# Performance work log

Measured on AMD Instinct MI355X. Metric: run time of the kernel, lower is better.

The kernel has to match this reference:

```python
import jax, jax.numpy as jnp
from jax import lax
import numpy as np

D_MODEL = 1024
BATCH = 4
SEQ = 4096
DEPTH = 1

GRID_W = 64
CTX_LEN = 256
D_MIX = D_MODEL
GDN_WIDTH = D_MIX // 2
GDN_HEADS = 4
GDN_DK = GDN_WIDTH // GDN_HEADS
GDN_DV = GDN_WIDTH // GDN_HEADS
GDN_CHUNK = 64
CONV_W = 4
CONV_PAD_L = 2
CONV_PAD_R = 1
LRU_WIDTH = D_MIX - GDN_WIDTH
LRU_BLOCKS = 8
LRU_BW = LRU_WIDTH // LRU_BLOCKS
LRU_C = 8.0
D_FF = 2816
N_MOD = 9
FFN_RESIDUAL = 0.5
EPS = 1e-6

OFF_Z = 3 * GDN_WIDTH
OFF_BA = 4 * GDN_WIDTH
OFF_RX = OFF_BA + 4 * GDN_HEADS
OFF_RG = OFF_RX + LRU_WIDTH
IN_COLS = OFF_RG + LRU_WIDTH


def rms_norm(x, g):
    xf = x.astype(jnp.float32)
    y = xf * lax.rsqrt(jnp.mean(xf * xf, axis=-1, keepdims=True) + EPS)
    return (y * g.astype(jnp.float32)).astype(x.dtype)


def modulate(h, shift, scale):
    return h * (1.0 + scale) + shift


def adaln(cvec, w_ada, b_ada):
    m = jax.nn.silu(cvec) @ w_ada + b_ada
    return jnp.split(m[:, None, :], N_MOD, axis=-1)


def ffn_sublayer(h, mods, g, w1, w3, w2):
    shift, scale, gate = mods
    u = modulate(rms_norm(h, g), shift, scale)
    return h + FFN_RESIDUAL * gate * ((jax.nn.silu(u @ w1) * (u @ w3)) @ w2)


def centred_dwconv(x, w, b=None):
    T = x.shape[1]
    xp = jnp.pad(x, ((0, 0), (CONV_PAD_L, CONV_PAD_R), (0, 0)))
    y = xp[:, 0:T] * w[0]
    for k in range(1, CONV_W):
        y = y + xp[:, k:k + T] * w[k]
    return y if b is None else y + b


def l2norm(t):
    return t * lax.rsqrt(jnp.sum(t * t, axis=-1, keepdims=True) + EPS)


def _ident(t):
    return t


def _flip(t):
    return jnp.flip(t, axis=1)


def to_column_major(t):
    B, T, C = t.shape
    rows = T // GRID_W
    return t.reshape(B, rows, GRID_W, C).transpose(0, 2, 1, 3).reshape(B, T, C)


def from_column_major(t):
    B, T, C = t.shape
    rows = T // GRID_W
    return t.reshape(B, GRID_W, rows, C).transpose(0, 2, 1, 3).reshape(B, T, C)


def gdn_chunk_scan(q, k, v, g, beta, s0, with_output):
    B, T, H, DK = q.shape
    DV = v.shape[-1]
    N = T // GDN_CHUNK

    def chunks(t):
        t = t.reshape((B, N, GDN_CHUNK, H) + t.shape[3:])
        return jnp.moveaxis(t, (1, 3), (0, 2))

    qc, kc, vc, gc, bc = chunks(q), chunks(k), chunks(v), chunks(g), chunks(beta)
    gcum = jnp.cumsum(gc, axis=-1)
    idx = jnp.arange(GDN_CHUNK)
    incl = idx[:, None] >= idx[None, :]
    strict = idx[:, None] > idx[None, :]
    diff = gcum[..., :, None] - gcum[..., None, :]
    decay = jnp.exp(jnp.where(incl, diff, -jnp.inf))
    kb = kc * bc[..., None]
    kk = jnp.einsum('nbhid,nbhjd->nbhij', kb, kc)
    a_mat = jnp.where(strict, kk * decay, 0.0) + jnp.eye(GDN_CHUNK, dtype=jnp.float32)
    rhs = jnp.concatenate([vc * bc[..., None], kb * jnp.exp(gcum)[..., None]], axis=-1)
    sol = lax.linalg.triangular_solve(a_mat, rhs, left_side=True, lower=True, unit_diagonal=True)
    u, w = sol[..., :DV], sol[..., DV:]

    if with_output:
        attn = jnp.where(incl, jnp.einsum('nbhid,nbhjd->nbhij', qc, kc) * decay, 0.0)

        def step_out(s, inp):
            q_n, k_n, u_n, w_n, g_n, attn_n = inp
            v_new = u_n - jnp.einsum('bhcd,bhde->bhce', w_n, s)
            g_last = g_n[..., -1:]
            out = (jnp.einsum('bhcd,bhde->bhce', q_n * jnp.exp(g_n)[..., None], s)
                   + jnp.einsum('bhij,bhje->bhie', attn_n, v_new))
            k_dec = k_n * jnp.exp(g_last - g_n)[..., None]
            s = s * jnp.exp(g_last)[..., None] + jnp.einsum('bhcd,bhce->bhde', k_dec, v_new)
            return s, out

        s_fin, out = lax.scan(step_out, s0, (qc, kc, u, w, gcum, attn))
        out = jnp.moveaxis(out, (0, 2), (1, 3)).reshape(B, T, H, DV)
        return out, s_fin

    def step_state(s, inp):
        k_n, u_n, w_n, g_n = inp
        v_new = u_n - jnp.einsum('bhcd,bhde->bhce', w_n, s)
        g_last = g_n[..., -1:]
        k_dec = k_n * jnp.exp(g_last - g_n)[..., None]
        s = s * jnp.exp(g_last)[..., None] + jnp.einsum('bhcd,bhce->bhde', k_dec, v_new)
        return s, None

    s_fin, _ = lax.scan(step_state, s0, (kc, u, w, gcum))
    return None, s_fin


def gdn_prepare(p, conv_w, a_log, dt_bias):
    B, T, _ = p.shape
    qkv = jax.nn.silu(centred_dwconv(p[..., :OFF_Z], conv_w)).astype(jnp.float32)
    q, k, v = jnp.split(qkv, 3, axis=-1)
    q = l2norm(q.reshape(B, T, GDN_HEADS, GDN_DK)) * (GDN_DK ** -0.5)
    k = l2norm(k.reshape(B, T, GDN_HEADS, GDN_DK))
    v = v.reshape(B, T, GDN_HEADS, GDN_DV)
    z = p[..., OFF_Z:OFF_BA]
    ba = p[..., OFF_BA:OFF_RX].astype(jnp.float32).reshape(B, T, 4, GDN_HEADS)
    beta = jax.nn.sigmoid(ba[:, :, 0:2])
    g = -jnp.exp(a_log.astype(jnp.float32)) * jax.nn.softplus(ba[:, :, 2:4] + dt_bias)
    return q, k, v, z, beta, g


def gdn_gated_norm(o, z, norm_w):
    B, T = o.shape[:2]
    zf = z.astype(jnp.float32).reshape(B, T, GDN_HEADS, GDN_DV)
    y = o * lax.rsqrt(jnp.mean(o * o, axis=-1, keepdims=True) + EPS) * norm_w.astype(jnp.float32) * jax.nn.silu(zf)
    return y.reshape(B, T, GDN_WIDTH)


def gdn_group(p_lat, p_ctx, conv_w, a_log, dt_bias, norm_w, with_ctx_out):
    q_l, k_l, v_l, z_l, beta_l, g_l = gdn_prepare(p_lat, conv_w, a_log, dt_bias)
    q_c, k_c, v_c, z_c, beta_c, g_c = gdn_prepare(p_ctx, conv_w, a_log, dt_bias)
    B = p_lat.shape[0]
    o_l, o_c = None, None
    for d in range(2):
        f = _flip if d else _ident
        s0 = jnp.zeros((B, GDN_HEADS, GDN_DK, GDN_DV), jnp.float32)
        oc, s_ctx = gdn_chunk_scan(f(q_c), f(k_c), f(v_c), f(g_c[:, :, d]), f(beta_c[:, :, d]), s0, with_ctx_out)
        ol, _ = gdn_chunk_scan(f(q_l), f(k_l), f(v_l), f(g_l[:, :, d]), f(beta_l[:, :, d]), s_ctx, True)
        o_l = f(ol) if o_l is None else o_l + f(ol)
        if with_ctx_out:
            o_c = f(oc) if o_c is None else o_c + f(oc)
    y_l = gdn_gated_norm(o_l, z_l, norm_w)
    y_c = gdn_gated_norm(o_c, z_c, norm_w) if with_ctx_out else None
    return y_l, y_c


def _lin_combine(e1, e2):
    a1, b1 = e1
    a2, b2 = e2
    return a1 * a2, a2 * b1 + b2


def rglru_scan(xs, w_gate, b_gate, lam, h0, reset_first):
    B, T, C = xs.shape
    xg = xs.reshape(B, T, LRU_BLOCKS, LRU_BW)
    gates = jax.nn.sigmoid(jnp.einsum('btnc,gncd->gbtnd', xg, w_gate.astype(jnp.float32)).reshape(2, B, T, C)
                           + b_gate.astype(jnp.float32)[:, None, None, :])
    r, i = gates[0], gates[1]
    log_a = -LRU_C * jax.nn.softplus(-lam.astype(jnp.float32)) * r
    a = jnp.exp(log_a)
    mult = jnp.sqrt(-jnp.expm1(2.0 * log_a))
    if reset_first:
        mult = mult.at[:, 0].set(1.0)
    b = mult * (i * xs)
    a_cum, h = lax.associative_scan(_lin_combine, (a, b), axis=1)
    return h + a_cum * h0[:, None, :]


def lru_group(p_lat, p_ctx, conv_w, conv_b, w_gate, b_gate, lam, with_ctx_out):
    x_l = centred_dwconv(to_column_major(p_lat[..., OFF_RX:OFF_RG]), conv_w, conv_b).astype(jnp.float32)
    x_c = centred_dwconv(p_ctx[..., OFF_RX:OFF_RG], conv_w, conv_b).astype(jnp.float32)
    B = p_lat.shape[0]
    h_l, h_c = None, None
    for d in range(2):
        f = _flip if d else _ident
        hc = rglru_scan(f(x_c), w_gate[d], b_gate[d], lam[d], jnp.zeros((B, LRU_WIDTH), jnp.float32), True)
        hl = rglru_scan(f(x_l), w_gate[d], b_gate[d], lam[d], hc[:, -1], False)
        h_l = f(hl) if h_l is None else h_l + f(hl)
        if with_ctx_out:
            h_c = f(hc) if h_c is None else h_c + f(hc)
    y_l = from_column_major(h_l) * jax.nn.gelu(p_lat[..., OFF_RG:].astype(jnp.float32))
    y_c = h_c * jax.nn.gelu(p_ctx[..., OFF_RG:].astype(jnp.float32)) if with_ctx_out else None
    return y_l, y_c


def token_mixing(p_lat, p_ctx, w_out, gdn_conv_w, gdn_a_log, gdn_dt_bias, gdn_norm_w,
                 lru_conv_w, lru_conv_b, lru_w_gate, lru_b_gate, lru_lambda, with_ctx_out):
    dt = p_lat.dtype
    a_l, a_c = gdn_group(p_lat, p_ctx, gdn_conv_w, gdn_a_log, gdn_dt_bias, gdn_norm_w, with_ctx_out)
    b_l, b_c = lru_group(p_lat, p_ctx, lru_conv_w, lru_conv_b, lru_w_gate, lru_b_gate, lru_lambda, with_ctx_out)
    y_l = jnp.concatenate([a_l, b_l], axis=-1).astype(dt) @ w_out
    y_c = jnp.concatenate([a_c, b_c], axis=-1).astype(dt) @ w_out if with_ctx_out else None
    return y_l, y_c


def setup_inputs(seed: int = 0) -> dict:
    key = jax.random.key(seed)
    ks = jax.random.split(key, 24)
    nrm = jax.random.normal
    f32 = jnp.float32
    x = nrm(ks[0], (BATCH, SEQ, D_MODEL), f32)
    c = nrm(ks[1], (BATCH, D_MODEL), f32)
    ctx = nrm(ks[2], (BATCH, CTX_LEN, D_MODEL), f32)
    c_ctx = nrm(ks[3], (D_MODEL,), f32)
    w_ada = nrm(ks[4], (DEPTH, D_MODEL, N_MOD * D_MODEL), f32) * (0.5 * D_MODEL ** -0.5)
    b_ada = nrm(ks[5], (DEPTH, N_MOD * D_MODEL), f32) * 0.01
    norm_g = 1.0 + 0.1 * nrm(ks[6], (DEPTH, 3, D_MODEL), f32)
    ffn_w1 = nrm(ks[7], (DEPTH, 2, D_MODEL, D_FF), f32) * D_MODEL ** -0.5
    ffn_w3 = nrm(ks[8], (DEPTH, 2, D_MODEL, D_FF), f32) * D_MODEL ** -0.5
    ffn_w2 = nrm(ks[9], (DEPTH, 2, D_FF, D_MODEL), f32) * D_FF ** -0.5
    w_in = nrm(ks[10], (DEPTH, D_MODEL, IN_COLS), f32) * D_MODEL ** -0.5
    w_out = nrm(ks[11], (DEPTH, D_MIX, D_MODEL), f32) * D_MIX ** -0.5
    gdn_conv_w = nrm(ks[12], (DEPTH, CONV_W, 3 * GDN_WIDTH), f32) * CONV_W ** -0.5
    gdn_a_log = jnp.log(jax.random.uniform(ks[13], (DEPTH, 2, GDN_HEADS), f32, 1.0, 16.0))
    dt = jnp.exp(jax.random.uniform(ks[14], (DEPTH, 2, GDN_HEADS), f32, np.log(1e-3), np.log(1e-1)))
    gdn_dt_bias = dt + jnp.log(-jnp.expm1(-dt))
    gdn_norm_w = 1.0 + 0.1 * nrm(ks[15], (DEPTH, GDN_DV), f32)
# ... rest of the reference not shown
```

## Files before the change

kernel.hip:

```cpp
#include <hip/hip_runtime.h>
#include <hip/hip_cooperative_groups.h>
#include <cstdio>
#include <cstdint>
namespace cg = cooperative_groups;

#ifndef ONE_LAUNCH
#define ONE_LAUNCH 1
#endif

#define LAS __attribute__((address_space(3)))
typedef unsigned short bf16_t;
typedef short bf16x8 __attribute__((ext_vector_type(8)));
typedef float f32x4 __attribute__((ext_vector_type(4)));
typedef float f32x2 __attribute__((ext_vector_type(2)));
typedef unsigned u32x4 __attribute__((ext_vector_type(4)));
typedef unsigned u32x2 __attribute__((ext_vector_type(2)));

constexpr int D = 1024, NB = 4, SEQ = 4096, CTXL = 256, FF = 2816;
constexpr int M_LAT = NB * SEQ, M_CTX = NB * CTXL, M_TOT = M_LAT + M_CTX;
constexpr int NMOD = 9 * D;
constexpr int IN_COLS = 3088, NIN = 3328;
constexpr int NCH = 68;
constexpr float EPS = 1e-6f;

constexpr size_t MiB = 1u << 20;
constexpr size_t WS_MODS = 1 * MiB, WS_BA = 2 * MiB, WS_GC = 4 * MiB, WS_LSUM = 5 * MiB, WS_LCAR = 7 * MiB + MiB / 2;
constexpr size_t WS_WOUT = 10 * MiB, WS_W1B = 12 * MiB, WS_W2B = 23 * MiB;
constexpr size_t WS_PA = 29 * MiB, WS_PB = 80 * MiB, WS_HID = 29 * MiB, WS_OF = 29 * MiB, WS_OB = 45 * MiB;
constexpr size_t WS_U = 131 * MiB, WS_W1A = 165 * MiB, WS_W2A = 176 * MiB, WS_WIN = 182 * MiB, WS_H1CTX = 189 * MiB;
constexpr size_t WS_QG = 131 * MiB, WS_KG = 148 * MiB, WS_WB = 165 * MiB, WS_UB = 199 * MiB, WS_ATT = 233 * MiB, WS_MIX = 131 * MiB;
constexpr size_t WS_END = 256 * MiB;
constexpr int LDS_BYTES = 147456;

__device__ __forceinline__ unsigned f2bf(float f) { unsigned u = __builtin_bit_cast(unsigned, f); return (u + 0x7fffu + ((u >> 16) & 1u)) >> 16; }
__device__ __forceinline__ unsigned pk2(float lo, float hi) { return f2bf(lo) | (f2bf(hi) << 16); }
__device__ __forceinline__ float bf2f(unsigned h) { return __builtin_bit_cast(float, h << 16); }
__device__ __forceinline__ float wave_sum(float v) {
#pragma unroll
    for (int o = 1; o < 64; o <<= 1) v += __shfl_xor(v, o);
    return v;
}
__device__ __forceinline__ float sigmoidf_(float x) { return 1.f / (1.f + __expf(-x)); }
__device__ __forceinline__ float siluf_(float x) { return x / (1.f + __expf(-x)); }
__device__ __forceinline__ float softplusf_(float x) { return x > 20.f ? x : log1pf(__expf(x)); }
__device__ __forceinline__ float geluf_(float x) { const float t = 0.7978845608f * (x + 0.044715f * x * x * x); return 0.5f * x * (1.f + tanhf(t)); }
#define LDS_WAIT() asm volatile("s_waitcnt lgkmcnt(0)" ::: "memory")

namespace pg8 {
constexpr int BM = 256, BK = 64, HALF = 128, HTB = HALF * BK * 2, NXCD = 8, WGM = 8;
__host__ __device__ __forceinline__ int lds_byte(int r, int c) { const int st = (r >> 4) * 2 + (c >> 5), rr = r & 15, cc = c & 31, ob = rr * 64 + cc * 2; return st * 1024 + (ob ^ (((ob >> 9) & 1) << 5)); }
__host__ __device__ __forceinline__ void stage_rc(int b, int& R, int& C) { const int st = b / 1024, sb = b % 1024, swz = sb ^ (((sb >> 9) & 1) << 5); R = (st >> 1) * 16 + swz / 64; C = (st & 1) * 32 + (swz % 64) / 2; }
struct Unit { int pm, pn; };
struct Gemm { const bf16_t* A; const bf16_t* Bt; int M, N, K; };
struct StaticOrder {
    int nM, nN, nwg, G, c;
    __device__ void init(int M, int N, int G_, int c_) { nM = M / BM; nN = N / BM; nwg = nM * nN; G = G_; c = c_; }
    __device__ bool next(int i, Unit& u) const {
        const long L = (long)i * G + c; if (L >= nwg) return false;
        int wgid = (int)L; { const int q = nwg / NXCD, r = nwg % NXCD, xcd = wgid % NXCD, off = wgid / NXCD; wgid = (xcd < r ? xcd * (q + 1) : r * (q + 1) + (xcd - r) * q) + off; }
        const int nig = WGM * nN, gid = wgid / nig, fm = gid * WGM, gsz = (nM - fm) < WGM ? (nM - fm) : WGM;
        u.pm = fm + ((wgid % nig) % gsz); u.pn = (wgid % nig) / gsz; return true;
    }
};
template <class Epi, bool ALIGN_EPI>
__device__ __forceinline__ void gemm_phase(LAS unsigned char* lds, const Gemm g, const StaticOrder& S, const Epi& E) {
    const int tid = threadIdx.x, wid = __builtin_amdgcn_readfirstlane(tid >> 6), lane = tid & 63, wr = wid >> 2, wc = wid & 3, fr = lane & 15, fq = lane >> 4;
    const int K = g.K, nt = K / BK;
    unsigned voffA[2];
#pragma unroll
    for (int i = 0; i < 2; ++i) { int R, C; stage_rc(tid * 16 + i * 8192, R, C); voffA[i] = (unsigned)(R * K + C) * 2u; }
    const size_t kstep = (size_t)(BK * 2);
    const size_t hstep = (size_t)HALF * K * 2;
    const size_t tstep = 2 * hstep;
    const unsigned ldsw = (unsigned)wid * 1024u;
    const int aoff = lds_byte(wr * 64 + fr, fq * 8), boff = lds_byte(wc * 32 + fr, fq * 8);
#define PG8_SA(b, h) (((b) * 2 + (h)) * HTB)
#define PG8_SB(b, h) ((4 + (b) * 2 + (h)) * HTB)
#define PG8_STAGE(bufoff, gbase, voff) do { _Pragma("unroll") for (int _i = 0; _i < 2; ++_i) \
        __builtin_amdgcn_global_load_lds((const unsigned*)((const char*)(gbase) + (voff)[_i]), (LAS unsigned*)(lds + (bufoff) + ldsw + _i * 8192), 16, 0, 0); } while (0)
#define PG8_LDA(dst, b, h) do { _Pragma("unroll") for (int m = 0; m < 4; ++m) _Pragma("unroll") for (int k = 0; k < 2; ++k) dst[m][k] = *(const LAS bf16x8*)(lds + PG8_SA(b, h) + aoff + m * 2048 + k * 1024); } while (0)
#define PG8_LDB(dst, b, h) do { _Pragma("unroll") for (int n = 0; n < 2; ++n) _Pragma("unroll") for (int k = 0; k < 2; ++k) dst[n][k] = *(const LAS bf16x8*)(lds + PG8_SB(b, h) + boff + n * 2048 + k * 1024); } while (0)
#define PG8_MMA(ai, bj, At, Bt) do { __builtin_amdgcn_s_setprio(1); _Pragma("unroll") for (int m = 0; m < 4; ++m) _Pragma("unroll") for (int n = 0; n < 2; ++n) _Pragma("unroll") for (int k = 0; k < 2; ++k) \
        acc[ai][bj][m][n] = __builtin_amdgcn_mfma_f32_16x16x32_bf16(Bt[n][k], At[m][k], acc[ai][bj][m][n], 0, 0, 0); __builtin_amdgcn_s_setprio(0); } while (0)
#define PG8_WAIT_V(n) asm volatile("s_waitcnt vmcnt(" #n ")" ::: "memory")
#define PG8_WAIT_L(n) asm volatile("s_waitcnt lgkmcnt(" #n ")" ::: "memory")
#define PG8_BAR __builtin_amdgcn_s_barrier()
#define PG8_SCHED __builtin_amdgcn_sched_barrier(0)
    Unit cur, nxt; int ui = 0;
    if (!S.next(0, cur)) return;
    f32x4 acc[2][2][4][2];
#pragma unroll
    for (int a = 0; a < 2; ++a)
#pragma unroll
        for (int b = 0; b < 2; ++b)
#pragma unroll
            for (int m = 0; m < 4; ++m)
#pragma unroll
                for (int n = 0; n < 2; ++n) acc[a][b][m][n] = (f32x4){0.f, 0.f, 0.f, 0.f};
    bf16x8 At[4][2], B0[2][2], B1[2][2];
    const char* cA = (const char*)g.A + (size_t)cur.pm * tstep; const char* cB = (const char*)g.Bt + (size_t)cur.pn * tstep;
    PG8_STAGE(PG8_SB(0, 0), cB, voffA); PG8_STAGE(PG8_SB(0, 1), cB + hstep, voffA); PG8_STAGE(PG8_SA(0, 0), cA, voffA); PG8_STAGE(PG8_SA(0, 1), cA + hstep, voffA);
    if (wr == 1) PG8_BAR;
    PG8_WAIT_V(2); PG8_BAR;
    PG8_STAGE(PG8_SB(1, 0), cB + kstep, voffA); PG8_STAGE(PG8_SA(1, 0), cA + kstep, voffA); PG8_STAGE(PG8_SB(1, 1), cB + hstep + kstep, voffA);
    PG8_WAIT_V(6); PG8_BAR;
    for (;;) {
        const bool has_next = S.next(ui + 1, nxt);
        const char* nA = has_next ? (const char*)g.A + (size_t)nxt.pm * tstep : cA; const char* nB = has_next ? (const char*)g.Bt + (size_t)nxt.pn * tstep : cB;
        for (int t = 0; t < nt; t += 2) {
            const bool last = (t == nt - 2);
            const char* a1 = cA + (size_t)(t + 1) * kstep;
            const char* a2 = last ? nA : cA + (size_t)(t + 2) * kstep; const char* b2 = last ? nB : cB + (size_t)(t + 2) * kstep;
            const char* a3 = a2 + kstep; const char* b3 = b2 + kstep;
            PG8_LDB(B0, 0, 0); PG8_LDB(B1, 0, 1); PG8_SCHED; PG8_LDA(At, 0, 0); PG8_STAGE(PG8_SA(1, 1), a1 + hstep, voffA);
            PG8_WAIT_V(8); PG8_WAIT_L(0); PG8_BAR; PG8_MMA(0, 0, At, B0); PG8_MMA(0, 1, At, B1); PG8_BAR; PG8_SCHED;
            PG8_LDA(At, 0, 1); PG8_STAGE(PG8_SB(0, 0), b2, voffA); PG8_STAGE(PG8_SB(0, 1), b2 + hstep, voffA); PG8_STAGE(PG8_SA(0, 0), a2, voffA);
            PG8_WAIT_V(8); PG8_WAIT_L(0); PG8_BAR; PG8_MMA(1, 0, At, B0); PG8_MMA(1, 1, At, B1); PG8_BAR; PG8_SCHED;
            PG8_LDB(B0, 1, 0); PG8_LDB(B1, 1, 1); PG8_SCHED; PG8_LDA(At, 1, 0); PG8_STAGE(PG8_SA(0, 1), a2 + hstep, voffA);
            PG8_WAIT_V(8); PG8_WAIT_L(0); PG8_BAR; PG8_MMA(0, 0, At, B0); PG8_MMA(0, 1, At, B1); PG8_BAR; PG8_SCHED;
            PG8_LDA(At, 1, 1); PG8_STAGE(PG8_SB(1, 0), b3, voffA); PG8_STAGE(PG8_SB(1, 1), b3 + hstep, voffA); PG8_STAGE(PG8_SA(1, 0), a3, voffA);
            PG8_WAIT_V(8); PG8_WAIT_L(0); PG8_BAR; PG8_MMA(1, 0, At, B0); PG8_MMA(1, 1, At, B1); PG8_BAR; PG8_SCHED;
        }
        if constexpr (ALIGN_EPI) { if (wr == 0) PG8_BAR; }
        E(acc, cur, wr, wc, fr, fq);
        if (!has_next) break;
#pragma unroll
        for (int a = 0; a < 2; ++a)
#pragma unroll
// ... 465 lines not shown
            const int d = tid >> 8, cc = tid & 255;
            const float* src = (cc < 128) ? VF + lo_ + cc : KF + lo_ + (cc - 128); const float* scl = ((cc < 128) ? RB : RBE) + lo_ + d * 64;
            bf16_t* dst = (bf16_t*)(P.ws + (cc < 128 ? WS_UB : WS_WB)) + ((size_t)((d * 4 + b) * 4 + h) * NCH + cn) * 64 * 128 + (cc & 127);
            int sb_ = d ? 63 * KP : 0, ss_ = d ? -KP : KP; asm volatile("" : "+v"(sb_), "+v"(ss_));
            gdn_solve((const LAS float*)src, (const LAS float*)scl, (const LAS float*)(AD + lo_ + d * 4096), dst, sb_, ss_);
        }
        __syncthreads();
    }
#undef PREP_DECODE
#undef PREP_PREFETCH
}

template <int MODE>
__device__ __forceinline__ void lru_item(const Ptrs& P, unsigned char* lds, int b, int cn, int nb, int tid, int lane, int wave) {
    const bool isctx = cn < 4; const int cl = isctx ? cn : cn - 4, L = isctx ? CTXL : SEQ, s0 = cl * 64;
    const bf16_t* PB = (const bf16_t*)(P.ws + WS_PB);
    float* xin = (float*)lds;
    float* xT = (float*)(lds + 17408);
    float* wg = (float*)(lds + 34816);
    f32x2* seg = (f32x2*)(lds + 100352);
#define rowof(s_) (isctx ? (size_t)(M_LAT + b * CTXL + (s_)) : (size_t)(b * SEQ + ((s_) & 63) * 64 + ((s_) >> 6)))
    for (int idx = tid; idx < 67 * 64; idx += 512) { const int si = idx >> 6, c = idx & 63, s = s0 - 2 + si;
        xin[idx] = (s >= 0 && s < L) ? bf2f(PB[rowof(s) * 1536 + 512 + nb * 64 + c]) : 0.f; }
    for (int idx = tid; idx < 4 * 4096; idx += 512) { const int dg = idx >> 12; wg[idx] = P.lwg[((size_t)dg * 8 + nb) * 4096 + (idx & 4095)]; }
    __syncthreads();
    { const int c = tid & 63, ig = tid >> 6, ch = nb * 64 + c;
      const float w0 = P.lconv[ch], w1 = P.lconv[512 + ch], w2 = P.lconv[1024 + ch], w3 = P.lconv[1536 + ch], bias = P.lconvb[ch];
#pragma unroll
      for (int ii = 0; ii < 8; ++ii) { const int i = ig * 8 + ii; xT[c * 68 + i] = bias + w0 * xin[i * 64 + c] + w1 * xin[(i + 1) * 64 + c] + w2 * xin[(i + 2) * 64 + c] + w3 * xin[(i + 3) * 64 + c]; } }
    __syncthreads();
    const int co = tid & 63, ig = tid >> 6, ch = nb * 64 + co;
    float acc[4][8];
#pragma unroll
    for (int q = 0; q < 4; ++q)
#pragma unroll
        for (int ii = 0; ii < 8; ++ii) acc[q][ii] = 0.f;
#pragma unroll 4
    for (int ci = 0; ci < 64; ++ci) { const f32x4 xa = *(const f32x4*)(xT + ci * 68 + ig * 8), xb = *(const f32x4*)(xT + ci * 68 + ig * 8 + 4);
        float wv[4];
#pragma unroll
        for (int q = 0; q < 4; ++q) wv[q] = wg[q * 4096 + ci * 64 + co];
#pragma unroll
        for (int q = 0; q < 4; ++q) {
#pragma unroll
            for (int ii = 0; ii < 4; ++ii) { acc[q][ii] += wv[q] * xa[ii]; acc[q][ii + 4] += wv[q] * xb[ii]; } } }
    float av[2][8], bv[2][8];
#pragma unroll
    for (int d = 0; d < 2; ++d) { const float bgr = P.lbg[(d * 2 + 0) * 512 + ch], bgi = P.lbg[(d * 2 + 1) * 512 + ch], sp = softplusf_(-P.llam[d * 512 + ch]);
#pragma unroll
        for (int ii = 0; ii < 8; ++ii) { const int i = ig * 8 + ii; const float xv = xT[co * 68 + i];
            const float r = sigmoidf_(acc[d * 2][ii] + bgr), ing = sigmoidf_(acc[d * 2 + 1][ii] + bgi), la = -8.f * sp * r;
            float mult = sqrtf(-expm1f(2.f * la));
            if (isctx && ((d == 0 && cn == 0 && i == 0) || (d == 1 && cn == 3 && i == 63))) mult = 1.f;
            av[d][ii] = __expf(la); bv[d][ii] = mult * ing * xv; } }
    { float A0 = 1.f, B0 = 0.f, A1 = 1.f, B1 = 0.f;
#pragma unroll
      for (int ii = 0; ii < 8; ++ii) { B0 = av[0][ii] * B0 + bv[0][ii]; A0 *= av[0][ii]; B1 = av[1][7 - ii] * B1 + bv[1][7 - ii]; A1 *= av[1][7 - ii]; }
      seg[(ig * 2 + 0) * 64 + co] = (f32x2){A0, B0}; seg[(ig * 2 + 1) * 64 + co] = (f32x2){A1, B1}; }
    __syncthreads();
    if constexpr (MODE == 0) {
        if (tid < 128) { const int d = tid >> 6; float At = 1.f, Bt = 0.f;
#pragma unroll
            for (int k = 0; k < 8; ++k) { const int sg = d ? 7 - k : k; const f32x2 v = seg[(sg * 2 + d) * 64 + co]; Bt = v[0] * Bt + v[1]; At *= v[0]; }
            ((f32x2*)(P.ws + WS_LSUM))[((size_t)(b * 2 + d) * NCH + cn) * 512 + ch] = (f32x2){At, Bt}; }
    } else {
        const float* CAR = (const float*)(P.ws + WS_LCAR);
        float hf = CAR[((size_t)(b * 2 + 0) * NCH + cn) * 512 + ch], hb = CAR[((size_t)(b * 2 + 1) * NCH + cn) * 512 + ch];
        for (int k = 0; k < ig; ++k) { const f32x2 v = seg[(k * 2 + 0) * 64 + co]; hf = v[0] * hf + v[1]; }
        for (int k = 7; k > ig; --k) { const f32x2 v = seg[(k * 2 + 1) * 64 + co]; hb = v[0] * hb + v[1]; }
        float o[8];
#pragma unroll
        for (int ii = 0; ii < 8; ++ii) { hf = av[0][ii] * hf + bv[0][ii]; o[ii] = hf; }
#pragma unroll
        for (int ii = 7; ii >= 0; --ii) { hb = av[1][ii] * hb + bv[1][ii]; o[ii] += hb; }
        bf16_t* MIX = (bf16_t*)(P.ws + WS_MIX);
#pragma unroll
        for (int ii = 0; ii < 8; ++ii) { const size_t row = rowof(s0 + ig * 8 + ii); const float gt = bf2f(PB[row * 1536 + 1024 + ch]);
            MIX[row * D + 512 + ch] = (bf16_t)f2bf(o[ii] * geluf_(gt)); }
    }
    __syncthreads();
#undef rowof
}
template <int MODE>
__device__ __forceinline__ void lru_phase(const Ptrs& P, unsigned char* lds, int tid, int lane, int wave, int bid, int G) {
    const int nb = bid & 7, slot = bid >> 3, nslots = G >> 3;
    const bf16_t* PB = (const bf16_t*)(P.ws + WS_PB);
    unsigned char* Wt = lds;
    float* xin = (float*)(lds + 36864);
    unsigned char* xb = lds + 54016;
    float* xc = (float*)(lds + 63232);
    f32x2* seg = (f32x2*)(lds + 80640);
    unsigned char* gtl = lds + 97024;
    unsigned char* otl = lds + 106240;
    for (int idx = tid; idx < 4 * 4096; idx += 512) { const int dg = idx >> 12, ci = (idx >> 6) & 63, co = idx & 63;
        *(bf16_t*)(Wt + dg * 9216 + co * 144 + ci * 2) = (bf16_t)f2bf(P.lwg[((size_t)dg * 8 + nb) * 4096 + (idx & 4095)]); }
    const int fr = lane & 15, fq = lane >> 4, nt = wave & 3, mh = wave >> 2;
    const int cch = nb * 64 + (tid & 63);
    const float cw0 = P.lconv[cch], cw1 = P.lconv[512 + cch], cw2 = P.lconv[1024 + cch], cw3 = P.lconv[1536 + cch], cbias = P.lconvb[cch];
    const int co = nt * 16 + fr, ch = nb * 64 + co;
    float bgr[2], bgi[2], sp[2];
#pragma unroll
    for (int d = 0; d < 2; ++d) { bgr[d] = P.lbg[(d * 2 + 0) * 512 + ch]; bgi[d] = P.lbg[(d * 2 + 1) * 512 + ch]; sp[d] = -8.f * softplusf_(-P.llam[d * 512 + ch]); }
    const int nitems = (MODE == 0) ? NB * NCH : NB * 64;
    u32x4 px[2], pg; px[0] = px[1] = pg = (u32x4){0u, 0u, 0u, 0u};
#define LRU_DECODE(j_, b_, cn_) const int b_ = (MODE == 0) ? (j_) / NCH : (j_) >> 6; const int cn_ = (MODE == 0) ? (j_) % NCH : 4 + ((j_) & 63);
#define LRU_ROW(b_, cn_, s_) ((cn_) < 4 ? (size_t)(M_LAT + (b_) * CTXL + (s_)) : (size_t)((b_) * SEQ + ((s_) & 63) * 64 + ((s_) >> 6)))
#define LRU_PREFETCH(j_) do { LRU_DECODE(j_, pb_, pcn_) const int pL_ = pcn_ < 4 ? CTXL : SEQ, ps0_ = (pcn_ < 4 ? pcn_ : pcn_ - 4) * 64; \
        _Pragma("unroll") for (int e_ = 0; e_ < 2; ++e_) { const int q_ = tid + 512 * e_, si_ = q_ >> 3, s_ = ps0_ - 2 + si_; \
            px[e_] = (q_ < 536 && s_ >= 0 && s_ < pL_) ? *(const u32x4*)(PB + LRU_ROW(pb_, pcn_, s_) * 1536 + 512 + nb * 64 + (q_ & 7) * 8) : (u32x4){0u, 0u, 0u, 0u}; } \
        if (MODE == 1) { const int i_ = tid >> 3; pg = *(const u32x4*)(PB + LRU_ROW(pb_, pcn_, ps0_ + i_) * 1536 + 1024 + nb * 64 + (tid & 7) * 8); } } while (0)
    if (slot < nitems) LRU_PREFETCH(slot);
    __syncthreads();
    for (int j = slot; j < nitems; j += nslots) {
        LRU_DECODE(j, b, cn)
        const bool isctx = cn < 4; const int s0 = (isctx ? cn : cn - 4) * 64;
#pragma unroll
        for (int e = 0; e < 2; ++e) { const int q = tid + 512 * e; if (q < 536) { float* dst = xin + (q >> 3) * 64 + (q & 7) * 8;
#pragma unroll
            for (int k = 0; k < 4; ++k) { dst[2 * k] = bf2f(px[e][k] & 0xffffu); dst[2 * k + 1] = bf2f(px[e][k] >> 16); } } }
        if (MODE == 1) *(u32x4*)(gtl + (tid >> 3) * 144 + (tid & 7) * 16) = pg;
        __syncthreads();
        if (j + nslots < nitems) LRU_PREFETCH(j + nslots);
        { const int c = tid & 63, ig = tid >> 6;
#pragma unroll
          for (int ii = 0; ii < 8; ++ii) { const int i = ig * 8 + ii; const float v = cbias + cw0 * xin[i * 64 + c] + cw1 * xin[(i + 1) * 64 + c] + cw2 * xin[(i + 2) * 64 + c] + cw3 * xin[(i + 3) * 64 + c];
              xc[i * 68 + c] = v; *(bf16_t*)(xb + i * 144 + c * 2) = (bf16_t)f2bf(v); } }
        __syncthreads();
        f32x4 acc[2][4];
#pragma unroll
        for (int m2 = 0; m2 < 2; ++m2)
#pragma unroll
            for (int dg = 0; dg < 4; ++dg) acc[m2][dg] = (f32x4){0.f, 0.f, 0.f, 0.f};
#pragma unroll
        for (int ks = 0; ks < 2; ++ks) { bf16x8 af[2];
#pragma unroll
            for (int m2 = 0; m2 < 2; ++m2) af[m2] = ldfrag(xb, (mh * 2 + m2) * 16 + fr, 144, ks * 64 + fq * 16);
#pragma unroll
            for (int dg = 0; dg < 4; ++dg) { const bf16x8 bfr = ldfrag(Wt + dg * 9216, nt * 16 + fr, 144, ks * 64 + fq * 16);
#pragma unroll
                for (int m2 = 0; m2 < 2; ++m2) acc[m2][dg] = __builtin_amdgcn_mfma_f32_16x16x32_bf16(af[m2], bfr, acc[m2][dg], 0, 0, 0); } }
        float av[2][2][4], bv[2][2][4];
#pragma unroll
        for (int m2 = 0; m2 < 2; ++m2)
#pragma unroll
            for (int jj = 0; jj < 4; ++jj) { const int i = (mh * 2 + m2) * 16 + fq * 4 + jj; const float xv = xc[i * 68 + co];
#pragma unroll
                for (int d = 0; d < 2; ++d) { const float r = sigmoidf_(acc[m2][d * 2][jj] + bgr[d]), ing = sigmoidf_(acc[m2][d * 2 + 1][jj] + bgi[d]), la = sp[d] * r;
                    float mult = sqrtf(-expm1f(2.f * la));
                    if (isctx && ((d == 0 && cn == 0 && i == 0) || (d == 1 && cn == 3 && i == 63))) mult = 1.f;
                    av[d][m2][jj] = __expf(la); bv[d][m2][jj] = mult * ing * xv; } }
#pragma unroll
        for (int m2 = 0; m2 < 2; ++m2) { const int sg = (mh * 2 + m2) * 4 + fq; float A0 = 1.f, B0 = 0.f, A1 = 1.f, B1 = 0.f;
#pragma unroll
            for (int jj = 0; jj < 4; ++jj) { B0 = av[0][m2][jj] * B0 + bv[0][m2][jj]; A0 *= av[0][m2][jj]; B1 = av[1][m2][3 - jj] * B1 + bv[1][m2][3 - jj]; A1 *= av[1][m2][3 - jj]; }
            seg[(sg * 2 + 0) * 64 + co] = (f32x2){A0, B0}; seg[(sg * 2 + 1) * 64 + co] = (f32x2){A1, B1}; }
        __syncthreads();
        if constexpr (MODE == 0) {
            if (tid < 128) { const int d = tid >> 6, c2 = tid & 63; float At = 1.f, Bt = 0.f;
#pragma unroll
                for (int k = 0; k < 16; ++k) { const int sg = d ? 15 - k : k; const f32x2 v = seg[(sg * 2 + d) * 64 + c2]; Bt = v[0] * Bt + v[1]; At *= v[0]; }
                ((f32x2*)(P.ws + WS_LSUM))[((size_t)(b * 2 + d) * NCH + cn) * 512 + nb * 64 + c2] = (f32x2){At, Bt}; }
        } else {
            const float* CAR = (const float*)(P.ws + WS_LCAR);
            float hf = CAR[((size_t)(b * 2 + 0) * NCH + cn) * 512 + ch], hb = CAR[((size_t)(b * 2 + 1) * NCH + cn) * 512 + ch];
            const int sg0 = (mh * 2) * 4 + fq;
            for (int k = 0; k < sg0; ++k) { const f32x2 v = seg[(k * 2 + 0) * 64 + co]; hf = v[0] * hf + v[1]; }
            for (int k = 15; k > sg0 + 4; --k) { const f32x2 v = seg[(k * 2 + 1) * 64 + co]; hb = v[0] * hb + v[1]; }
            float o[2][4];
#pragma unroll
            for (int jj = 0; jj < 4; ++jj) { hf = av[0][0][jj] * hf + bv[0][0][jj]; o[0][jj] = hf; }
#pragma unroll
            for (int k = 1; k < 4; ++k) { const f32x2 v = seg[((sg0 + k) * 2 + 0) * 64 + co]; hf = v[0] * hf + v[1]; }
#pragma unroll
            for (int jj = 0; jj < 4; ++jj) { hf = av[0][1][jj] * hf + bv[0][1][jj]; o[1][jj] = hf; }
#pragma unroll
            for (int jj = 3; jj >= 0; --jj) { hb = av[1][1][jj] * hb + bv[1][1][jj]; o[1][jj] += hb; }
#pragma unroll
            for (int k = 3; k >= 1; --k) { const f32x2 v = seg[((sg0 + k) * 2 + 1) * 64 + co]; hb = v[0] * hb + v[1]; }
#pragma unroll
            for (int jj = 3; jj >= 0; --jj) { hb = av[1][0][jj] * hb + bv[1][0][jj]; o[0][jj] += hb; }
#pragma unroll
            for (int m2 = 0; m2 < 2; ++m2)
#pragma unroll
                for (int jj = 0; jj < 4; ++jj) { const int i = (mh * 2 + m2) * 16 + fq * 4 + jj; const float gt = bf2f(*(const bf16_t*)(gtl + i * 144 + co * 2));
                    *(bf16_t*)(otl + i * 144 + co * 2) = (bf16_t)f2bf(o[m2][jj] * geluf_(gt)); }
            __syncthreads();
            { const int i = tid >> 3; bf16_t* MIX = (bf16_t*)(P.ws + WS_MIX);
              *(u32x4*)(MIX + LRU_ROW(b, cn, s0 + i) * D + 512 + nb * 64 + (tid & 7) * 8) = *(const u32x4*)(otl + i * 144 + (tid & 7) * 16); }
        }
        __syncthreads();
    }
#undef LRU_DECODE
#undef LRU_ROW
#undef LRU_PREFETCH
}
__device__ __forceinline__ void lru_carry(const Ptrs& P, int gt) {
    const int b = gt >> 10, d = (gt >> 9) & 1, ch = gt & 511;
    const f32x2* SUM = (const f32x2*)(P.ws + WS_LSUM) + (size_t)(b * 2 + d) * NCH * 512 + ch; float* CAR = (float*)(P.ws + WS_LCAR) + (size_t)(b * 2 + d) * NCH * 512 + ch;
    float carry = 0.f;
    for (int s0 = 0; s0 < NCH; s0 += 17) {
        f32x2 v[17];
#pragma unroll
        for (int k = 0; k < 17; ++k) v[k] = SUM[(size_t)chunk_of(d, s0 + k) * 512];
#pragma unroll
        for (int k = 0; k < 17; ++k) { CAR[(size_t)chunk_of(d, s0 + k) * 512] = carry; carry = v[k][0] * carry + v[k][1]; }
    }
}

__device__ __forceinline__ void gdn_combine(const Ptrs& P, int gw, int NGW, int lane) {
    const bf16_t* OF = (const bf16_t*)(P.ws + WS_OF); const bf16_t* OB = (const bf16_t*)(P.ws + WS_OB); const bf16_t* PB = (const bf16_t*)(P.ws + WS_PB); bf16_t* MIX = (bf16_t*)(P.ws + WS_MIX);
    float nw[8];
#pragma unroll
    for (int j = 0; j < 8; ++j) nw[j] = P.gnormw[(lane * 8 + j) & 127];
    for (int m = gw; m < M_LAT; m += NGW) {
        const u32x4 a = *(const u32x4*)(OF + (size_t)m * 512 + lane * 8), c = *(const u32x4*)(OB + (size_t)m * 512 + lane * 8), z = *(const u32x4*)(PB + (size_t)m * 1536 + lane * 8);
        float o[8], zz[8]; float ss = 0.f;
#pragma unroll
        for (int j = 0; j < 4; ++j) { o[2 * j] = bf2f(a[j] & 0xffffu) + bf2f(c[j] & 0xffffu); o[2 * j + 1] = bf2f(a[j] >> 16) + bf2f(c[j] >> 16); zz[2 * j] = bf2f(z[j] & 0xffffu); zz[2 * j + 1] = bf2f(z[j] >> 16); }
#pragma unroll
        for (int j = 0; j < 8; ++j) ss += o[j] * o[j];
        ss += __shfl_xor(ss, 1); ss += __shfl_xor(ss, 2); ss += __shfl_xor(ss, 4); ss += __shfl_xor(ss, 8);
        const float rs = rsqrtf(ss * (1.f / 128.f) + EPS);
        u32x4 w;
        w.x = pk2(o[0] * rs * nw[0] * siluf_(zz[0]), o[1] * rs * nw[1] * siluf_(zz[1])); w.y = pk2(o[2] * rs * nw[2] * siluf_(zz[2]), o[3] * rs * nw[3] * siluf_(zz[3]));
        w.z = pk2(o[4] * rs * nw[4] * siluf_(zz[4]), o[5] * rs * nw[5] * siluf_(zz[5])); w.w = pk2(o[6] * rs * nw[6] * siluf_(zz[6]), o[7] * rs * nw[7] * siluf_(zz[7]));
        *(u32x4*)(MIX + (size_t)m * D + lane * 8) = w;
    }
}

#define RLX_AGENT __ATOMIC_RELAXED, __HIP_MEMORY_SCOPE_AGENT
#define XB_TMO      128
#define XB_XCNT(j)  (256  + 64 * (j))
#define XB_XSUB(j)  (1280 + 64 * (j))
#define XB_XGEN(j)  (2304 + 64 * (j))
#define XB_TOP      3328
#define XB_TOPGEN   3392
#define XCD_BAR_WORDS 3456
#define XB_SPIN_CAP (1u << 18)

__device__ __forceinline__ unsigned xb_ld(unsigned* p)              { return __hip_atomic_load(p, __ATOMIC_RELAXED, __HIP_MEMORY_SCOPE_AGENT); }
__device__ __forceinline__ unsigned xb_add(unsigned* p, unsigned v) { return __hip_atomic_fetch_add(p, v, __ATOMIC_RELAXED, __HIP_MEMORY_SCOPE_AGENT); }
__device__ __forceinline__ unsigned xb_xcc_id() { return (unsigned)__builtin_amdgcn_s_getreg((3 << 11) | 20) & 0xFu; }
#define XB_SPIN(cond, bar) do { unsigned _sp = 0; while (cond) { __builtin_amdgcn_s_sleep(1); \
    if ((++_sp & 255u) == 0u) { if (xb_ld(&(bar)[XB_TMO])) break; if (_sp > XB_SPIN_CAP) { atomicAdd(&(bar)[XB_TMO], 1u); break; } } } } while (0)

struct XcdBarrier {
    unsigned* bar; unsigned x;
    volatile LAS unsigned* st;
};

__device__ __forceinline__ XcdBarrier xcd_barrier_post(unsigned* bar, volatile LAS unsigned* st) {
    XcdBarrier b; b.bar = bar; b.x = xb_xcc_id(); b.st = st;
    if (threadIdx.x == 0) (void)xb_add(&bar[XB_XCNT(b.x)], 1u);
    return b;
}
__device__ __forceinline__ void xcd_barrier_complete(unsigned* bar, unsigned x, unsigned& nloc, unsigned& nx) {
    const unsigned G = gridDim.x * gridDim.y * gridDim.z;
    unsigned sum, cnt, mine, sp = 0u;
    for (;;) {
        sum = 0u; cnt = 0u; mine = 0u;
#pragma unroll
        for (unsigned j = 0; j < 16; ++j) { const unsigned c = xb_ld(&bar[XB_XCNT(j)]); sum += c; cnt += (c > 0u) ? 1u : 0u; mine = (j == x) ? c : mine; }
        if (sum == G) break;
        __builtin_amdgcn_s_sleep(1);
        if ((++sp & 255u) == 0u) { if (xb_ld(&bar[XB_TMO])) break; if (sp > XB_SPIN_CAP) { atomicAdd(&bar[XB_TMO], 1u); break; } }
    }
    nloc = mine > 0u ? mine : 1u; nx = cnt > 0u ? cnt : 1u;
}

__device__ __forceinline__ void xcd_barrier(const XcdBarrier& b) {
    asm volatile("s_waitcnt vmcnt(0)" ::: "memory");
    __syncthreads();
    if (threadIdx.x == 0) {
        unsigned* bar = b.bar;
        __builtin_amdgcn_s_waitcnt(0);
        unsigned nloc = b.st[0], nx = b.st[1];
        if (nloc == 0u) { xcd_barrier_complete(bar, b.x, nloc, nx); b.st[0] = nloc; b.st[1] = nx; }
        const unsigned old = xb_add(&bar[XB_XSUB(b.x)], 1u);
        const unsigned gen = old / nloc;
        if (old + 1u == (gen + 1u) * nloc) {
            __builtin_amdgcn_fence(__ATOMIC_RELEASE, "agent");
            asm volatile("s_waitcnt vmcnt(0)" ::: "memory");
            const unsigned og = xb_add(&bar[XB_TOP], 1u);
            const unsigned tg = og / nx;
            if (og + 1u == (tg + 1u) * nx) xb_add(&bar[XB_TOPGEN], 1u);
            else XB_SPIN(xb_ld(&bar[XB_TOPGEN]) == tg, bar);
            __builtin_amdgcn_fence(__ATOMIC_ACQUIRE, "agent");
            xb_add(&bar[XB_XGEN(b.x)], 1u);
            asm volatile("s_waitcnt vmcnt(0)" ::: "memory");
        } else {
            XB_SPIN(xb_ld(&bar[XB_XGEN(b.x)]) == gen, bar);
            __builtin_amdgcn_fence(__ATOMIC_ACQUIRE, "agent");
            asm volatile("s_waitcnt vmcnt(0)" ::: "memory");
        }
    }
    __syncthreads();
}


struct Args { const float* in[22]; float* out; unsigned char* ws; int ph_lo, ph_hi; };
constexpr int N_PHASES = 14;

__global__ void __launch_bounds__(512, 2) fwd_kernel(Args args) {
    extern __shared__ __attribute__((aligned(16))) unsigned char lds[];
    const int tid = threadIdx.x, lane = tid & 63, wave = __builtin_amdgcn_readfirstlane(tid >> 6);
    const int G = gridDim.x, bid = blockIdx.x, gw = bid * 8 + wave, NGW = G * 8;
    Ptrs P;
    P.x = args.in[0]; P.c = args.in[1]; P.ctx = args.in[2]; P.cctx = args.in[3]; P.w_ada = args.in[4]; P.b_ada = args.in[5]; P.norm_g = args.in[6];
    P.w1 = args.in[7]; P.w3 = args.in[8]; P.w2 = args.in[9]; P.w_in = args.in[10]; P.w_out = args.in[11]; P.gconv = args.in[12]; P.galog = args.in[13]; P.gdtb = args.in[14];
    P.gnormw = args.in[15]; P.lconv = args.in[16]; P.lconvb = args.in[17]; P.lwg = args.in[18]; P.lbg = args.in[19]; P.llam = args.in[20]; P.fng = args.in[21];
    P.out = args.out; P.ws = args.ws;
    unsigned char* ws = args.ws;
    const float* mods = (const float*)(ws + WS_MODS);
    bf16_t* U = (bf16_t*)(ws + WS_U); bf16_t* HID = (bf16_t*)(ws + WS_HID); float* H1CTX = (float*)(ws + WS_H1CTX);
    LAS unsigned char* ldsl = (LAS unsigned char*)lds;
    const int lo = args.ph_lo, hi = args.ph_hi;
#ifndef REP_MASK
#define REP_MASK 0
#endif
#ifndef SKIP_MASK
#define SKIP_MASK 0
#endif
#define IN(k) (!((SKIP_MASK >> (k)) & 1) && lo <= (k) && (k) < hi)
#define SEAM(k) do { if (IN(k) && IN((k) + 1)) { if ((k) == 0) cg::this_grid().sync(); else xcd_barrier(bar); } } while (0)
    volatile LAS unsigned* MISC = (volatile LAS unsigned*)(ldsl + LDS_BYTES - 64);
    if (tid == 0) { MISC[0] = 0u; MISC[1] = 0u; }
    __syncthreads();
    XcdBarrier bar = xcd_barrier_post((unsigned*)ws + 4096, MISC);

    if (IN(0)) for (int rep_ = 0; rep_ < 1 + ((REP_MASK >> 0) & 1); ++rep_) { if (rep_) __syncthreads(); phase_prologue(P, lds, tid, lane, wave, bid, G); } SEAM(0);
    if (IN(1)) for (int rep_ = 0; rep_ < 1 + ((REP_MASK >> 1) & 1); ++rep_) { if (rep_) __syncthreads(); phase_norm_mod(P.x, P.ctx, M_TOT, P.norm_g, mods, 0, 1, U, gw, NGW, lane); } SEAM(1);
    if (IN(2)) for (int rep_ = 0; rep_ < 1 + ((REP_MASK >> 2) & 1); ++rep_) { if (rep_) __syncthreads(); pg8::Gemm g{U, (const bf16_t*)(ws + WS_W1A), M_TOT, 2 * FF, D}; pg8::StaticOrder S; S.init(M_TOT, 2 * FF, G, bid); pg8::EpiSwiglu E{HID};
        pg8::gemm_phase<pg8::EpiSwiglu, true>(ldsl, g, S, E); } SEAM(2);
    if (IN(3)) for (int rep_ = 0; rep_ < 1 + ((REP_MASK >> 3) & 1); ++rep_) { if (rep_) __syncthreads(); pg8::Gemm g{HID, (const bf16_t*)(ws + WS_W2A), M_TOT, D, FF}; pg8::StaticOrder S; S.init(M_TOT, D, G, bid);
        pg8::EpiRes E{P.x, P.ctx, P.out, H1CTX, mods + 2 * D, 0.5f}; pg8::gemm_phase<pg8::EpiRes, true>(ldsl, g, S, E); } SEAM(3);
    if (IN(4)) for (int rep_ = 0; rep_ < 1 + ((REP_MASK >> 4) & 1); ++rep_) { if (rep_) __syncthreads(); phase_norm_mod(P.out, H1CTX, M_TOT, P.norm_g + D, mods, 3, 4, U, gw, NGW, lane); } SEAM(4);
    if (IN(5)) for (int rep_ = 0; rep_ < 1 + ((REP_MASK >> 5) & 1); ++rep_) { if (rep_) __syncthreads(); pg8::Gemm g{U, (const bf16_t*)(ws + WS_WIN), M_TOT, NIN, D}; pg8::StaticOrder S; S.init(M_TOT, NIN, G, bid);
        pg8::EpiIn E{(bf16_t*)(ws + WS_PA), (bf16_t*)(ws + WS_PB), (float*)(ws + WS_BA)}; pg8::gemm_phase<pg8::EpiIn, true>(ldsl, g, S, E); } SEAM(5);
    if (IN(6)) for (int rep_ = 0; rep_ < 1 + ((REP_MASK >> 6) & 1); ++rep_) { if (rep_) __syncthreads();
        gdn_prep_phase(P, lds, tid, lane, wave, bid, G);
        __syncthreads(); lru_phase<0>(P, lds, tid, lane, wave, bid, G);
    } SEAM(6);
    if (IN(7)) for (int rep_ = 0; rep_ < 1 + ((REP_MASK >> 7) & 1); ++rep_) { if (rep_) __syncthreads();
        for (int j = 0; j < 8; ++j) if ((G - 1 - j) % G == bid) lru_carry(P, j * 512 + tid);
        for (int it = bid; it < 128; it += G) { gdn_scan_item(P, lds, it, tid, lane, wave); __syncthreads(); }
    } SEAM(7);
    if (IN(8)) for (int rep_ = 0; rep_ < 1 + ((REP_MASK >> 8) & 1); ++rep_) { if (rep_) __syncthreads();
        gdn_combine(P, gw, NGW, lane);
        __syncthreads(); lru_phase<1>(P, lds, tid, lane, wave, bid, G);
    } SEAM(8);
    if (IN(9)) for (int rep_ = 0; rep_ < 1 + ((REP_MASK >> 9) & 1); ++rep_) { if (rep_) __syncthreads(); pg8::Gemm g{(const bf16_t*)(ws + WS_MIX), (const bf16_t*)(ws + WS_WOUT), M_LAT, D, D}; pg8::StaticOrder S; S.init(M_LAT, D, G, bid);
        pg8::EpiRes E{P.out, P.out, P.out, P.out, mods + 5 * D, 1.0f}; pg8::gemm_phase<pg8::EpiRes, true>(ldsl, g, S, E); } SEAM(9);
    if (IN(10)) for (int rep_ = 0; rep_ < 1 + ((REP_MASK >> 10) & 1); ++rep_) { if (rep_) __syncthreads(); phase_norm_mod(P.out, P.out, M_LAT, P.norm_g + 2 * D, mods, 6, 7, U, gw, NGW, lane); } SEAM(10);
    if (IN(11)) for (int rep_ = 0; rep_ < 1 + ((REP_MASK >> 11) & 1); ++rep_) { if (rep_) __syncthreads(); pg8::Gemm g{U, (const bf16_t*)(ws + WS_W1B), M_LAT, 2 * FF, D}; pg8::StaticOrder S; S.init(M_LAT, 2 * FF, G, bid); pg8::EpiSwiglu E{HID};
        pg8::gemm_phase<pg8::EpiSwiglu, true>(ldsl, g, S, E); } SEAM(11);
    if (IN(12)) for (int rep_ = 0; rep_ < 1 + ((REP_MASK >> 12) & 1); ++rep_) { if (rep_) __syncthreads(); pg8::Gemm g{HID, (const bf16_t*)(ws + WS_W2B), M_LAT, D, FF}; pg8::StaticOrder S; S.init(M_LAT, D, G, bid);
        pg8::EpiRes E{P.out, P.out, P.out, P.out, mods + 8 * D, 0.5f}; pg8::gemm_phase<pg8::EpiRes, true>(ldsl, g, S, E); } SEAM(12);
    if (IN(13)) for (int rep_ = 0; rep_ < 1 + ((REP_MASK >> 13) & 1); ++rep_) { if (rep_) __syncthreads();
        for (int m = gw; m < M_LAT; m += NGW) { float* row = P.out + (size_t)m * D; f32x4 v[4]; float ss = 0.f;
#pragma unroll
            for (int j = 0; j < 4; ++j) { v[j] = *(const f32x4*)(row + 4 * lane + 256 * j); ss += (v[j][0] * v[j][0] + v[j][1] * v[j][1]) + (v[j][2] * v[j][2] + v[j][3] * v[j][3]); }
            const float rstd = rsqrtf(wave_sum(ss) * (1.f / D) + EPS);
#pragma unroll
            for (int j = 0; j < 4; ++j) { const f32x4 gv = *(const f32x4*)(P.fng + 4 * lane + 256 * j); *(f32x4*)(row + 4 * lane + 256 * j) = v[j] * rstd * gv; } }
    }
#undef IN
#undef SEAM
}

extern "C" void kernel_launch(void* const* d_in, const int* in_sizes, int n_in, void* d_out, int out_size, void* d_ws, size_t ws_size, hipStream_t stream) {
    static int grid = 0;
    if (grid == 0) {
        if (n_in != 22 || out_size != M_LAT * D || ws_size < WS_END) { fprintf(stderr, "kernel_launch: unexpected shapes (n_in %d, out %d, ws %zu)\n", n_in, out_size, ws_size); grid = -1; return; }
        int dev = 0, cus = 0, per_cu = 0;
        hipGetDevice(&dev); hipDeviceGetAttribute(&cus, hipDeviceAttributeMultiprocessorCount, dev);
        if (hipFuncSetAttribute((const void*)fwd_kernel, hipFuncAttributeMaxDynamicSharedMemorySize, LDS_BYTES) != hipSuccess) { fprintf(stderr, "kernel_launch: hipFuncSetAttribute failed\n"); grid = -1; return; }
        if (hipOccupancyMaxActiveBlocksPerMultiprocessor(&per_cu, (const void*)fwd_kernel, 512, LDS_BYTES) != hipSuccess || per_cu < 1) { fprintf(stderr, "kernel_launch: occupancy query gives %d\n", per_cu); per_cu = 1; }
        (void)hipGetLastError();
        grid = cus;
        fprintf(stderr, "kernel_launch: grid %d (cus %d, per_cu %d)\n", grid, cus, per_cu);
    }
    if (grid < 0) return;
    Args a{};
    for (int i = 0; i < 22; ++i) a.in[i] = (const float*)d_in[i];
    a.out = (float*)d_out; a.ws = (unsigned char*)d_ws;
    if (hipMemsetAsync(d_ws, 0, 65536, stream) != hipSuccess) { fprintf(stderr, "kernel_launch: memset failed\n"); return; }
#if ONE_LAUNCH
    a.ph_lo = 0; a.ph_hi = N_PHASES;
    void* kargs[] = {&a};
    hipError_t e = hipLaunchCooperativeKernel((const void*)fwd_kernel, dim3(grid), dim3(512), kargs, LDS_BYTES, stream);
    if (e != hipSuccess) fprintf(stderr, "kernel_launch: cooperative launch failed: %s\n", hipGetErrorString(e));
#else
    for (int p = 0; p < N_PHASES; ++p) { a.ph_lo = p; a.ph_hi = p + 1; hipLaunchKernelGGL(fwd_kernel, dim3(grid), dim3(512), LDS_BYTES, stream, a); }
#endif
}
```

Measured before the change: 1.436 ms.

## Run LRU scan concurrently with GDN scan by splitting workgroups, with sub-barriers

The phase after the input projection is restructured. Workgroups 0-127 run the GDN chunk scan while workgroups 128-255 run both LRU passes and the carry propagation, synchronised among themselves by a custom atomic counter barrier, so the two head groups overlap instead of running in separate phases. The grid is fixed at 256 workgroups, and the LRU output is staged in the PB buffer and copied into MIX during gdn_combine. Activation functions also switch to fast reciprocal and sqrt intrinsics, and GELU's tanh becomes an exp-based form. This risks load imbalance between the two groups, and the counter barrier includes a spin timeout fallback.

```diff
diff --git a/kernel.hip b/kernel.hip
--- a/kernel.hip
+++ b/kernel.hip
@@ -40,10 +40,10 @@
     for (int o = 1; o < 64; o <<= 1) v += __shfl_xor(v, o);
     return v;
 }
-__device__ __forceinline__ float sigmoidf_(float x) { return 1.f / (1.f + __expf(-x)); }
-__device__ __forceinline__ float siluf_(float x) { return x / (1.f + __expf(-x)); }
+__device__ __forceinline__ float sigmoidf_(float x) { return __builtin_amdgcn_rcpf(1.f + __expf(-x)); }
+__device__ __forceinline__ float siluf_(float x) { return x * __builtin_amdgcn_rcpf(1.f + __expf(-x)); }
 __device__ __forceinline__ float softplusf_(float x) { return x > 20.f ? x : log1pf(__expf(x)); }
-__device__ __forceinline__ float geluf_(float x) { const float t = 0.7978845608f * (x + 0.044715f * x * x * x); return 0.5f * x * (1.f + tanhf(t)); }
+__device__ __forceinline__ float geluf_(float x) { const float t = 0.7978845608f * (x + 0.044715f * x * x * x); return x * __builtin_amdgcn_rcpf(1.f + __expf(-2.f * t)); }
 #define LDS_WAIT() asm volatile("s_waitcnt lgkmcnt(0)" ::: "memory")
 
 namespace pg8 {
@@ -675,8 +675,7 @@
 #undef rowof
 }
 template <int MODE>
-__device__ __forceinline__ void lru_phase(const Ptrs& P, unsigned char* lds, int tid, int lane, int wave, int bid, int G) {
-    const int nb = bid & 7, slot = bid >> 3, nslots = G >> 3;
+__device__ __forceinline__ void lru_phase(const Ptrs& P, unsigned char* lds, int tid, int lane, int wave, int nb, int slot, int nslots) {
     const bf16_t* PB = (const bf16_t*)(P.ws + WS_PB);
     unsigned char* Wt = lds;
     float* xin = (float*)(lds + 36864);
@@ -739,9 +738,10 @@
             for (int jj = 0; jj < 4; ++jj) { const int i = (mh * 2 + m2) * 16 + fq * 4 + jj; const float xv = xc[i * 68 + co];
 #pragma unroll
                 for (int d = 0; d < 2; ++d) { const float r = sigmoidf_(acc[m2][d * 2][jj] + bgr[d]), ing = sigmoidf_(acc[m2][d * 2 + 1][jj] + bgi[d]), la = sp[d] * r;
-                    float mult = sqrtf(-expm1f(2.f * la));
+                    const float aa = __expf(la);
+                    float mult = __builtin_amdgcn_sqrtf(fmaxf(1.f - aa * aa, 0.f));
                     if (isctx && ((d == 0 && cn == 0 && i == 0) || (d == 1 && cn == 3 && i == 63))) mult = 1.f;
-                    av[d][m2][jj] = __expf(la); bv[d][m2][jj] = mult * ing * xv; } }
+                    av[d][m2][jj] = aa; bv[d][m2][jj] = mult * ing * xv; } }
 #pragma unroll
         for (int m2 = 0; m2 < 2; ++m2) { const int sg = (mh * 2 + m2) * 4 + fq; float A0 = 1.f, B0 = 0.f, A1 = 1.f, B1 = 0.f;
 #pragma unroll
@@ -778,8 +778,8 @@
                 for (int jj = 0; jj < 4; ++jj) { const int i = (mh * 2 + m2) * 16 + fq * 4 + jj; const float gt = bf2f(*(const bf16_t*)(gtl + i * 144 + co * 2));
                     *(bf16_t*)(otl + i * 144 + co * 2) = (bf16_t)f2bf(o[m2][jj] * geluf_(gt)); }
             __syncthreads();
-            { const int i = tid >> 3; bf16_t* MIX = (bf16_t*)(P.ws + WS_MIX);
-              *(u32x4*)(MIX + LRU_ROW(b, cn, s0 + i) * D + 512 + nb * 64 + (tid & 7) * 8) = *(const u32x4*)(otl + i * 144 + (tid & 7) * 16); }
+            { const int i = tid >> 3; bf16_t* PBw = (bf16_t*)(P.ws + WS_PB);
+              *(u32x4*)(PBw + LRU_ROW(b, cn, s0 + i) * 1536 + 1024 + nb * 64 + (tid & 7) * 8) = *(const u32x4*)(otl + i * 144 + (tid & 7) * 16); }
         }
         __syncthreads();
     }
@@ -818,6 +818,7 @@
         w.x = pk2(o[0] * rs * nw[0] * siluf_(zz[0]), o[1] * rs * nw[1] * siluf_(zz[1])); w.y = pk2(o[2] * rs * nw[2] * siluf_(zz[2]), o[3] * rs * nw[3] * siluf_(zz[3]));
         w.z = pk2(o[4] * rs * nw[4] * siluf_(zz[4]), o[5] * rs * nw[5] * siluf_(zz[5])); w.w = pk2(o[6] * rs * nw[6] * siluf_(zz[6]), o[7] * rs * nw[7] * siluf_(zz[7]));
         *(u32x4*)(MIX + (size_t)m * D + lane * 8) = w;
+        *(u32x4*)(MIX + (size_t)m * D + 512 + lane * 8) = *(const u32x4*)(PB + (size_t)m * 1536 + 1024 + lane * 8);
     }
 }
 
@@ -890,6 +891,21 @@
     __syncthreads();
 }
 
+
+__device__ __forceinline__ void sub_barrier(unsigned* cnt, unsigned target) {
+    asm volatile("s_waitcnt vmcnt(0)" ::: "memory");
+    __syncthreads();
+    if (threadIdx.x == 0) {
+        __builtin_amdgcn_fence(__ATOMIC_RELEASE, "agent");
+        asm volatile("s_waitcnt vmcnt(0)" ::: "memory");
+        (void)__hip_atomic_fetch_add(cnt, 1u, __ATOMIC_RELAXED, __HIP_MEMORY_SCOPE_AGENT);
+        unsigned sp = 0u;
+        while (__hip_atomic_load(cnt, __ATOMIC_RELAXED, __HIP_MEMORY_SCOPE_AGENT) < target) { __builtin_amdgcn_s_sleep(1); if (++sp > (1u << 22)) break; }
+        __builtin_amdgcn_fence(__ATOMIC_ACQUIRE, "agent");
+        asm volatile("s_waitcnt vmcnt(0)" ::: "memory");
+    }
+    __syncthreads();
+}
 
 struct Args { const float* in[22]; float* out; unsigned char* ws; int ph_lo, ph_hi; };
 constexpr int N_PHASES = 14;
@@ -932,15 +948,21 @@
         pg8::EpiIn E{(bf16_t*)(ws + WS_PA), (bf16_t*)(ws + WS_PB), (float*)(ws + WS_BA)}; pg8::gemm_phase<pg8::EpiIn, true>(ldsl, g, S, E); } SEAM(5);
     if (IN(6)) for (int rep_ = 0; rep_ < 1 + ((REP_MASK >> 6) & 1); ++rep_) { if (rep_) __syncthreads();
         gdn_prep_phase(P, lds, tid, lane, wave, bid, G);
-        __syncthreads(); lru_phase<0>(P, lds, tid, lane, wave, bid, G);
     } SEAM(6);
     if (IN(7)) for (int rep_ = 0; rep_ < 1 + ((REP_MASK >> 7) & 1); ++rep_) { if (rep_) __syncthreads();
-        for (int j = 0; j < 8; ++j) if ((G - 1 - j) % G == bid) lru_carry(P, j * 512 + tid);
-        for (int it = bid; it < 128; it += G) { gdn_scan_item(P, lds, it, tid, lane, wave); __syncthreads(); }
+        if (bid < 128) { gdn_scan_item(P, lds, bid, tid, lane, wave); }
+        else {
+            unsigned* cnt = (unsigned*)ws + 8192;
+            const int nb = bid & 7, slot = (bid - 128) >> 3;
+            lru_phase<0>(P, lds, tid, lane, wave, nb, slot, 16);
+            sub_barrier(cnt, 128u);
+            if (slot == 0) lru_carry(P, nb * 512 + tid);
+            sub_barrier(cnt + 64, 128u);
+            lru_phase<1>(P, lds, tid, lane, wave, nb, slot, 16);
+        }
     } SEAM(7);
     if (IN(8)) for (int rep_ = 0; rep_ < 1 + ((REP_MASK >> 8) & 1); ++rep_) { if (rep_) __syncthreads();
         gdn_combine(P, gw, NGW, lane);
-        __syncthreads(); lru_phase<1>(P, lds, tid, lane, wave, bid, G);
     } SEAM(8);
     if (IN(9)) for (int rep_ = 0; rep_ < 1 + ((REP_MASK >> 9) & 1); ++rep_) { if (rep_) __syncthreads(); pg8::Gemm g{(const bf16_t*)(ws + WS_MIX), (const bf16_t*)(ws + WS_WOUT), M_LAT, D, D}; pg8::StaticOrder S; S.init(M_LAT, D, G, bid);
         pg8::EpiRes E{P.out, P.out, P.out, P.out, mods + 5 * D, 1.0f}; pg8::gemm_phase<pg8::EpiRes, true>(ldsl, g, S, E); } SEAM(9);
@@ -970,7 +992,8 @@
         if (hipFuncSetAttribute((const void*)fwd_kernel, hipFuncAttributeMaxDynamicSharedMemorySize, LDS_BYTES) != hipSuccess) { fprintf(stderr, "kernel_launch: hipFuncSetAttribute failed\n"); grid = -1; return; }
         if (hipOccupancyMaxActiveBlocksPerMultiprocessor(&per_cu, (const void*)fwd_kernel, 512, LDS_BYTES) != hipSuccess || per_cu < 1) { fprintf(stderr, "kernel_launch: occupancy query gives %d\n", per_cu); per_cu = 1; }
         (void)hipGetLastError();
-        grid = cus;
+        grid = 256;
+        if (cus * per_cu < 256) { fprintf(stderr, "kernel_launch: device too small (%d x %d)\n", cus, per_cu); grid = -1; return; }
         fprintf(stderr, "kernel_launch: grid %d (cus %d, per_cu %d)\n", grid, cus, per_cu);
     }
     if (grid < 0) return;
```

After: 1.316 ms. -8.4%, faster.
